# Kernel tuning notes

Hardware: AMD Instinct MI355X
Metric: run time of the kernel (lower is better)

The kernel has to match this reference:

```python
import jax
import jax.numpy as jnp
from jax import lax

D_MODEL = 1024
BATCH = 4
SEQ = 8192
DEPTH = 4

CHUNK = 64
N_MIXERS = 4
Q_BLOCK = 128
NORM_EPS = 1e-6
D_FF = 4 * D_MODEL

SB_HEADS = 16
SB_HEAD_DIM = D_MODEL // SB_HEADS
HG_HEADS = 8
HG_KEY_DIM = D_MODEL // HG_HEADS
HG_VAL_DIM = D_MODEL // HG_HEADS
RW_HEAD_DIM = 64
RW_HEADS = D_MODEL // RW_HEAD_DIM
RW_DECAY_LORA = 64
RW_AAA_LORA = 64
RW_GATE_LORA = 128
RW_GN_EPS = 64e-5
RW_DECAY_OFFSET = 0.5
SC_WIDTH = 3

N_SB = (DEPTH + N_MIXERS - 1) // N_MIXERS
N_HG = (DEPTH + N_MIXERS - 2) // N_MIXERS
N_RW = (DEPTH + N_MIXERS - 3) // N_MIXERS
N_SC = (DEPTH + N_MIXERS - 4) // N_MIXERS


def rms_norm(x, g):
    xf = x.astype(jnp.float32)
    y = xf * lax.rsqrt(jnp.mean(jnp.square(xf), axis=-1, keepdims=True) + NORM_EPS)
    return (y * g.astype(jnp.float32)).astype(x.dtype)


def squared_relu_mlp(x, w_up, w_down):
    return jnp.square(jax.nn.relu(x @ w_up)) @ w_down


def stick_breaking_mixer(xn, w_qkv, w_out):
    B, S, _ = xn.shape
    qkv = xn @ w_qkv
    q, k, v = jnp.split(qkv, 3, axis=-1)
    heads = lambda t: t.reshape(B, S, SB_HEADS, SB_HEAD_DIM).transpose(0, 2, 1, 3)
    q, k, v = heads(q), heads(k), heads(v)
    scale = SB_HEAD_DIM ** -0.5
    outs = []
    for blk in range(S // Q_BLOCK):
        start = blk * Q_BLOCK
        end = start + Q_BLOCK
        kb, vb = k[:, :, :end], v[:, :, :end]
        z = jnp.einsum('bhqd,bhkd->bhqk', q[:, :, start:end], kb).astype(jnp.float32) * scale
        mask = jnp.arange(end)[None, :] < (start + jnp.arange(Q_BLOCK))[:, None]
        log_rest = jnp.where(mask, jax.nn.log_sigmoid(-z), 0.0)
        suffix = lax.cumsum(log_rest, axis=3, reverse=True) - log_rest
        attn = jnp.where(mask, jnp.exp(jax.nn.log_sigmoid(z) + suffix), 0.0)
        outs.append(jnp.einsum('bhqk,bhkd->bhqd', attn.astype(vb.dtype), vb))
    o = jnp.concatenate(outs, axis=2).transpose(0, 2, 1, 3).reshape(B, S, D_MODEL)
    return o @ w_out


def hgrn_lower_bound(table, layer_idx):
    p = jax.nn.softmax(table.astype(jnp.float32), axis=0)
    c = jnp.cumsum(p, axis=0)
    return c[layer_idx] - c[0]


def hgrn2_mixer(xn, w_in, lb, norm_g, w_out):
    B, S, _ = xn.shape
    nc = S // CHUNK
    proj = (xn @ w_in).astype(jnp.float32)
    q, fz, iv, g = jnp.split(proj, 4, axis=-1)
    q = jax.nn.silu(q)
    log_f = jnp.logaddexp(jnp.log(lb), jnp.log1p(-lb) + jax.nn.log_sigmoid(fz))
    kf = -jnp.expm1(log_f)

    def chunks(t, dim):
        return t.reshape(B, nc, CHUNK, HG_HEADS, dim).transpose(1, 0, 3, 2, 4)

    causal = jnp.tril(jnp.ones((CHUNK, CHUNK), dtype=bool))

    def step(state, inp):
        qc, lfc, kc, vc = inp
        b = lax.cumsum(lfc, axis=2)
        inter = jnp.einsum('bhtk,bhkv->bhtv', qc * jnp.exp(b), state)
        diff = b[:, :, :, None, :] - b[:, :, None, :, :]
        decay = jnp.exp(jnp.where(causal[None, None, :, :, None], diff, -jnp.inf))
        scores = jnp.einsum('bhtk,bhtsk,bhsk->bhts', qc, decay, kc)
        intra = jnp.einsum('bhts,bhsv->bhtv', scores, vc)
        b_last = b[:, :, -1:, :]
        new_state = (jnp.exp(b_last[:, :, 0, :])[..., None] * state
                     + jnp.einsum('bhsk,bhsv->bhkv', kc * jnp.exp(b_last - b), vc))
        return new_state, inter + intra

    s0 = jnp.zeros((B, HG_HEADS, HG_KEY_DIM, HG_VAL_DIM), jnp.float32)
    _, o = lax.scan(step, s0, (chunks(q, HG_KEY_DIM), chunks(log_f, HG_KEY_DIM),
                               chunks(kf, HG_KEY_DIM), chunks(iv, HG_VAL_DIM)))
    o = o.transpose(1, 0, 3, 2, 4).reshape(B, S, HG_HEADS, HG_VAL_DIM)
    o = o * lax.rsqrt(jnp.mean(jnp.square(o), axis=-1, keepdims=True) + NORM_EPS)
    o = o.reshape(B, S, D_MODEL) * norm_g * jax.nn.silu(g)
    return (o @ w_out).astype(xn.dtype)


def rwkv7_mixer(xn, mix, w_in, w0, w1, w2, a0, a1, a2, g1, g2, k_k, k_a, r_k, ln_g, ln_b, w_out):
    B, S, _ = xn.shape
    xf = xn.astype(jnp.float32)
    xx = jnp.pad(xf, ((0, 0), (1, 0), (0, 0)))[:, :S] - xf
    lerp = lambda c: xf + xx * mix[c]
    r = lerp(0) @ w_in[0]
    k = lerp(1) @ w_in[1]
    v = lerp(2) @ w_in[2]
    w_log = -jax.nn.softplus(-(w0 + jnp.tanh(lerp(3) @ w1) @ w2)) - RW_DECAY_OFFSET
    decay = jnp.exp(-jnp.exp(w_log))
    a = jax.nn.sigmoid(a0 + (lerp(4) @ a1) @ a2)
    g = jax.nn.sigmoid(lerp(5) @ g1) @ g2
    heads = lambda t: t.reshape(B, S, RW_HEADS, RW_HEAD_DIM)
    kk = heads(k * k_k)
    kk = kk / jnp.maximum(jnp.linalg.norm(kk, axis=-1, keepdims=True), 1e-12)
    k = k * (1.0 + (a - 1.0) * k_a)
    r_h, k_h, v_h, w_h, a_h = heads(r), heads(k), heads(v), heads(decay), heads(a)
    tm = lambda t: jnp.swapaxes(t, 0, 1)

    def step(state, inp):
        r_t, w_t, k_t, v_t, kk_t, a_t = inp
        sa = jnp.einsum('bhvk,bhk->bhv', state, -kk_t)
        state = (state * w_t[:, :, None, :]
                 + sa[..., None] * (kk_t * a_t)[:, :, None, :]
                 + v_t[..., None] * k_t[:, :, None, :])
        return state, jnp.einsum('bhvk,bhk->bhv', state, r_t)

    s0 = jnp.zeros((B, RW_HEADS, RW_HEAD_DIM, RW_HEAD_DIM), jnp.float32)
    _, y = lax.scan(step, s0, (tm(r_h), tm(w_h), tm(k_h), tm(v_h), tm(kk), tm(a_h)))
    y = jnp.swapaxes(y, 0, 1)
    mu = jnp.mean(y, axis=-1, keepdims=True)
    var = jnp.mean(jnp.square(y - mu), axis=-1, keepdims=True)
    yn = ((y - mu) * lax.rsqrt(var + RW_GN_EPS)).reshape(B, S, D_MODEL) * ln_g + ln_b
    bonus = jnp.sum(r_h * k_h * r_k, axis=-1, keepdims=True) * v_h
    out = (yn + bonus.reshape(B, S, D_MODEL)) * g
    return (out @ w_out).astype(xn.dtype)


def short_conv_mixer(xn, w_in, conv_w, conv_b, w_out):
    bg, cg, hx = jnp.split(xn @ w_in, 3, axis=-1)
    u = cg * hx
    y = lax.conv_general_dilated(u, conv_w[:, None, :].astype(u.dtype), window_strides=(1,),
                                 padding=[(SC_WIDTH - 1, 0)],
                                 dimension_numbers=('NWC', 'WIO', 'NWC'),
                                 feature_group_count=D_MODEL) + conv_b
    return (bg * y) @ w_out


def setup_inputs(seed: int = 0) -> dict:
    key = jax.random.key(seed)
    ks = list(jax.random.split(key, 40))
    nrm = lambda shape, scale: scale * jax.random.normal(ks.pop(), shape, jnp.float32)
    D = D_MODEL
    inv = D ** -0.5
    return {
        'x': nrm((BATCH, SEQ, D), 1.0),
        'norm_mix_g': 1.0 + nrm((DEPTH, D), 0.02),
        'norm_ffn_g': 1.0 + nrm((DEPTH, D), 0.02),
        'ffn_w_up': nrm((DEPTH, D, D_FF), inv),
        'ffn_w_down': nrm((DEPTH, D_FF, D), D_FF ** -0.5),
        'final_norm_g': 1.0 + nrm((D,), 0.02),
        'sb_w_qkv': nrm((N_SB, D, 3 * D), inv),
        'sb_w_out': nrm((N_SB, D, D), inv),
        'hg_w_in': nrm((N_HG, D, 4 * D), inv),
        'hg_lower_bounds': nrm((DEPTH, D), 0.1),
        'hg_norm_g': 1.0 + nrm((N_HG, D), 0.02),
        'hg_w_out': nrm((N_HG, D, D), inv),
        'rw_mix': jax.random.uniform(ks.pop(), (N_RW, 6, D), jnp.float32),
        'rw_w_in': nrm((N_RW, 3, D, D), inv),
        'rw_w0': nrm((N_RW, D), 0.5),
        'rw_w1': nrm((N_RW, D, RW_DECAY_LORA), inv),
        'rw_w2': nrm((N_RW, RW_DECAY_LORA, D), 0.5 * RW_DECAY_LORA ** -0.5),
        'rw_a0': nrm((N_RW, D), 0.1),
        'rw_a1': nrm((N_RW, D, RW_AAA_LORA), inv),
        'rw_a2': nrm((N_RW, RW_AAA_LORA, D), 0.5 * RW_AAA_LORA ** -0.5),
        'rw_g1': nrm((N_RW, D, RW_GATE_LORA), inv),
        'rw_g2': nrm((N_RW, RW_GATE_LORA, D), RW_GATE_LORA ** -0.5),
        'rw_k_k': 0.85 + nrm((N_RW, D), 0.02),
        'rw_k_a': 1.0 + nrm((N_RW, D), 0.02),
        'rw_r_k': nrm((N_RW, RW_HEADS, RW_HEAD_DIM), 0.1),
        'rw_ln_g': 1.0 + nrm((N_RW, D), 0.02),
        'rw_ln_b': nrm((N_RW, D), 0.02),
        'rw_w_out': nrm((N_RW, D, D), inv),
        'sc_w_in': nrm((N_SC, D, 3 * D), inv),
        'sc_conv_w': nrm((N_SC, SC_WIDTH, D), SC_WIDTH ** -0.5),
        'sc_conv_b': nrm((N_SC, D), 0.02),
        'sc_w_out': nrm((N_SC, D, D), inv),
    }


def reference(x, norm_mix_g, norm_ffn_g, ffn_w_up, ffn_w_down, final_norm_g,
              sb_w_qkv, sb_w_out, hg_w_in, hg_lower_bounds, hg_norm_g, hg_w_out,
              rw_mix, rw_w_in, rw_w0, rw_w1, rw_w2, rw_a0, rw_a1, rw_a2, rw_g1, rw_g2,
              rw_k_k, rw_k_a, rw_r_k, rw_ln_g, rw_ln_b, rw_w_out,
              sc_w_in, sc_conv_w, sc_conv_b, sc_w_out):
    h = x
    for i in range(DEPTH):
        m, j = i % N_MIXERS, i // N_MIXERS
        xn = rms_norm(h, norm_mix_g[i])
        if m == 0:
            y = stick_breaking_mixer(xn, sb_w_qkv[j], sb_w_out[j])
        elif m == 1:
            lb = hgrn_lower_bound(hg_lower_bounds, i)
            y = hgrn2_mixer(xn, hg_w_in[j], lb, hg_norm_g[j], hg_w_out[j])
        elif m == 2:
            y = rwkv7_mixer(xn, rw_mix[j], rw_w_in[j], rw_w0[j], rw_w1[j], rw_w2[j],
                            rw_a0[j], rw_a1[j], rw_a2[j], rw_g1[j], rw_g2[j],
                            rw_k_k[j], rw_k_a[j], rw_r_k[j], rw_ln_g[j], rw_ln_b[j], rw_w_out[j])
        else:
            y = short_conv_mixer(xn, sc_w_in[j], sc_conv_w[j], sc_conv_b[j], sc_w_out[j])
        h = h + y
        h = h + squared_relu_mlp(rms_norm(h, norm_ffn_g[i]), ffn_w_up[i], ffn_w_down[i])
    return rms_norm(h, final_norm_g)
```

## Files before the change

kernel.hip:

```cpp
#include <hip/hip_runtime.h>
#include <hip/hip_cooperative_groups.h>
#include <cstdio>
#include <cstdint>
namespace cg = cooperative_groups;
namespace pg8 {
#define PG8_LAS __attribute__((address_space(3)))
typedef unsigned short bf16_t;
typedef short bf16x8 __attribute__((ext_vector_type(8)));
typedef float f32x4 __attribute__((ext_vector_type(4)));
typedef unsigned u32x4 __attribute__((ext_vector_type(4)));
constexpr int BM = 256, BK = 64, HALF = 128, HTB = HALF * BK * 2  , STAGE_BYTES = 8 * HTB, NXCD = 8, WGM = 8;

__host__ __device__ __forceinline__ int lds_byte(int r, int c) { const int st = (r >> 4) * 2 + (c >> 5), rr = r & 15, cc = c & 31, ob = rr * 64 + cc * 2; return st * 1024 + (ob ^ (((ob >> 9) & 1) << 5)); }
__host__ __device__ __forceinline__ void stage_rc(int b, int& R, int& C) { const int st = b / 1024, sb = b % 1024, swz = sb ^ (((sb >> 9) & 1) << 5); R = (st >> 1) * 16 + swz / 64; C = (st & 1) * 32 + (swz % 64) / 2; }
__host__ __device__ __forceinline__ int perm32(int rho) { const int n = rho >> 4, i = rho & 15; return 8 * (i >> 2) + 4 * n + (i & 3); }

struct Unit { int pm, pn; };
struct Gemm { const bf16_t* A; const bf16_t* Bt; int M, N, K; };

struct StaticOrder {
    int nM, nN, nwg, G, c;
    __host__ __device__ void init(int M, int N, int G_, int c_) { nM = M / BM; nN = N / BM; nwg = nM * nN; G = G_; c = c_; }
    __host__ __device__ bool next(int i, Unit& u) const {
        const long L = (long)i * G + c; if (L >= nwg) return false;
// ... 161 lines not shown
#pragma unroll
                for (int bj = 0; bj < 2; ++bj)
#pragma unroll
                    for (int n = 0; n < 2; ++n) pre[m][bj][n] = *(const f32x4*)(base + off + bj * HALF + n * 16); }
#pragma unroll
            for (int m = 0; m < 4; ++m) {
                const int row = u.pm * BM + ai * HALF + wr * 64 + m * 16 + fr; const size_t off = (size_t)row * 1024 + col0;
                float ss = 0.f;
#pragma unroll
                for (int bj = 0; bj < 2; ++bj)
#pragma unroll
                    for (int n = 0; n < 2; ++n) {
                        const f32x4 o = pre[m][bj][n] + acc[ai][bj][m][n];
                        *(f32x4*)(out + off + bj * HALF + n * 16) = o;
                        u32x2 w; w.x = cvt_pk_bf16(o[0], o[1]); w.y = cvt_pk_bf16(o[2], o[3]);
                        *(u32x2*)(hb + off + bj * HALF + n * 16) = w;
                        ss += (o[0] * o[0] + o[1] * o[1]) + (o[2] * o[2] + o[3] * o[3]);
                    }
                ss += __shfl_xor(ss, 16); ss += __shfl_xor(ss, 32);
                if (fq == 0) rsq[(size_t)row * 16 + u.pn * 4 + wc] = ss;
            }
        }
    }
};
template <class Epi, class Sched, bool ALIGN_EPI = false, bool SP2 = false>
__device__ __forceinline__ void gemm_phase(PG8_LAS unsigned char* lds, const Gemm g, const Sched& S, const Epi& E) {
    int tid_ = threadIdx.x; asm volatile("" : "+v"(tid_)); const int tid = tid_, wid = __builtin_amdgcn_readfirstlane(tid >> 6), lane = tid & 63, wr = wid >> 2, wc = wid & 3, fr = lane & 15, fq = lane >> 4;
    const int K = g.K, nt = K / BK;
    unsigned voffA[2], voffB[2];
#pragma unroll
    for (int i = 0; i < 2; ++i) { int R, C; stage_rc(tid * 16 + i * 8192, R, C); const int Rb = Epi::PERM ? ((R & ~31) + perm32(R & 31)) : R;
// ... 256 lines not shown
            for (int dt = 0; dt < 4; ++dt) {
                bf16x8 va; va[0] = (short)vv[dt][0]; va[1] = (short)vv[dt][1]; va[2] = (short)vv[dt][2]; va[3] = (short)vv[dt][3]; va[4] = 0; va[5] = 0; va[6] = 0; va[7] = 0;
                o[dt] = __builtin_amdgcn_mfma_f32_16x16x32_bf16(va, pb, o[dt], 0, 0, 0);
            }
            if (__builtin_amdgcn_ballot_w64(carry != 0.f) == 0ull) break;
        }
#undef ATT_LOAD
        bf16* op = O + (rowb + t0 + fr) * 1024 + h * 64 + fq * 4;
#pragma unroll
        for (int dt = 0; dt < 4; ++dt) { v2u w; w.x = pk2(o[dt][0], o[dt][1]); w.y = pk2(o[dt][2], o[dt][3]); *(v2u*)(op + 16 * dt) = w; }
    }
}

typedef unsigned u32x4_t __attribute__((ext_vector_type(4)));
__device__ __forceinline__ bf16x8 mk8(unsigned a, unsigned b, unsigned c, unsigned d) { const u32x4_t t = {a, b, c, d}; return __builtin_bit_cast(bf16x8, t); }
__device__ __forceinline__ void hg_prep(bf16* QS, bf16* KF, bf16* KT, float* DB, int gw, int ngw, int lane) {
    for (int it = gw; it < (M / 16) * 4; it += ngw) {
        const int chunk = it >> 2, c = (it & 3) * 256 + 4 * lane;
        const size_t base = (size_t)chunk * 16 * 1024 + c;
        v2u kin[16], qin[16];
#pragma unroll
        for (int t = 0; t < 16; ++t) { kin[t] = *(const v2u*)(KF + base + (size_t)t * 1024); qin[t] = *(const v2u*)(QS + base + (size_t)t * 1024); }
        float b[4] = {0.f, 0.f, 0.f, 0.f};
        unsigned ktp[4][8];
#pragma unroll
        for (int t2 = 0; t2 < 8; ++t2) {
            float kt2[2][4];
#pragma unroll
            for (int u = 0; u < 2; ++u) {
                const int t = 2 * t2 + u;
                const f32x4 kf = bf4(kin[t]), q = bf4(qin[t]);
                float qt[4];
#pragma unroll
// ... 4 lines not shown
                    qt[j] = q[j] * e; kt2[u][j] = kf[j] * __builtin_amdgcn_rcpf(e);
                }
                v2u qo; qo.x = pk2(qt[0], qt[1]); qo.y = pk2(qt[2], qt[3]); *(v2u*)(QS + base + (size_t)t * 1024) = qo;
                v2u ko; ko.x = pk2(kt2[u][0], kt2[u][1]); ko.y = pk2(kt2[u][2], kt2[u][3]); *(v2u*)(KF + base + (size_t)t * 1024) = ko;
            }
#pragma unroll
            for (int j = 0; j < 4; ++j) ktp[j][t2] = pk2(kt2[0][j], kt2[1][j]);
        }
        f32x4 dv; dv[0] = __builtin_amdgcn_exp2f(b[0]); dv[1] = __builtin_amdgcn_exp2f(b[1]); dv[2] = __builtin_amdgcn_exp2f(b[2]); dv[3] = __builtin_amdgcn_exp2f(b[3]);
        *(f32x4*)(DB + (size_t)chunk * 1024 + c) = dv;
#pragma unroll
        for (int j = 0; j < 4; ++j) { v4u* kp = (v4u*)(KT + ((size_t)chunk * 1024 + c + j) * 16);
            kp[0] = (v4u){ktp[j][0], ktp[j][1], ktp[j][2], ktp[j][3]}; kp[1] = (v4u){ktp[j][4], ktp[j][5], ktp[j][6], ktp[j][7]}; }
    }
}
__device__ __forceinline__ void hg_local(const bf16* KT, const bf16* IV, const float* DB, float* SL, float* DT) {
    int tid_ = threadIdx.x; asm volatile("" : "+v"(tid_)); const int tid = tid_, lane = tid & 63, w = __builtin_amdgcn_readfirstlane(tid >> 6), fr = lane & 15, fq = lane >> 4;
    for (int unit = blockIdx.x; unit < 256; unit += gridDim.x) {
        const int seg = unit & 7, bh = unit >> 3, h = bh & 7, b = bh >> 3;
        if (seg == 7) continue;
        f32x4 S[8], DTt[8];
#pragma unroll
        for (int kt = 0; kt < 8; ++kt) { S[kt] = (f32x4){0.f, 0.f, 0.f, 0.f}; DTt[kt] = (f32x4){1.f, 1.f, 1.f, 1.f}; }
        const size_t m0 = (size_t)b * SEQ + (size_t)seg * 1024;
        v2u kt1[8], kt2[8]; f32x4 d1[8], d2[8]; unsigned short v1_[4], v2_[4];
#define HGL_LOAD(KTV, DV, VV, CJ) { const int cj_ = (CJ) < 64 ? (CJ) : 63; const size_t chunk_ = (m0 >> 4) + cj_, mrow_ = m0 + 16 * cj_; \
          _Pragma("unroll") for (int kt = 0; kt < 8; ++kt) { KTV[kt] = *(const v2u*)(KT + (chunk_ * 1024 + 128 * h + 16 * kt + fr) * 16 + 4 * fq); DV[kt] = *(const f32x4*)(DB + chunk_ * 1024 + 128 * h + 16 * kt + 4 * fq); } \
          const bf16* vp_ = IV + (mrow_ + 4 * fq) * 1024 + 128 * h + 16 * w + fr; VV[0] = vp_[0]; VV[1] = vp_[1024]; VV[2] = vp_[2048]; VV[3] = vp_[3072]; }
        HGL_LOAD(kt1, d1, v1_, 0) HGL_LOAD(kt2, d2, v2_, 1)
        for (int ci = 0; ci < 64; ++ci) {
            v2u ktv[8]; f32x4 dv[8];
#pragma unroll
            for (int kt = 0; kt < 8; ++kt) { ktv[kt] = kt1[kt]; dv[kt] = d1[kt]; kt1[kt] = kt2[kt]; d1[kt] = d2[kt]; }
            const unsigned v0 = v1_[0], v1 = v1_[1], v2 = v1_[2], v3 = v1_[3];
// ... 103 lines not shown
        for (int j = 0; j < 4; ++j) {
            const int c = 4 * lane + 256 * j;
            const f32x4 gc = *(const f32x4*)(g + c);
            const f32x4 xp = x[0][j] * gc * r3[0], x0 = x[1][j] * gc * r3[1], x1 = x[2][j] * gc * r3[2];
            const f32x4 d0 = xp - x0, d1 = x0 - x1;
            v2u o;
            o.x = pk2(x0[0], x0[1]); o.y = pk2(x0[2], x0[3]); *(v2u*)(A2 + (size_t)m * 2048 + c) = o;
            o.x = pk2(d0[0], d0[1]); o.y = pk2(d0[2], d0[3]); *(v2u*)(A2 + (size_t)m * 2048 + 1024 + c) = o;
            o.x = pk2(x1[0], x1[1]); o.y = pk2(x1[2], x1[3]); *(v2u*)(A2 + (size_t)(m + 1) * 2048 + c) = o;
            o.x = pk2(d1[0], d1[1]); o.y = pk2(d1[2], d1[3]); *(v2u*)(A2 + (size_t)(m + 1) * 2048 + 1024 + c) = o;
        }
    }
}
constexpr int RWS_AH = 0, RWS_RB = 2048, RWS_KGT = 4096, RWS_BGT = 6144, RWS_G15 = 8192, RWS_KNI = 8448, RWS_WVI = 9472, RWS_VCI = 10496, RWS_SLOT = 11264;
constexpr int RWT_AB = 0, RWT_BT = 2048, RWT_KT = 4096, RWT_ABT = 6144, RWT_NM = 0  , RWT_TM = 2048  , RWT_BYTES = 8192;
constexpr int RW_NSLOT = 9, RW_NPROD = 7, RW_RING = RW_NSLOT * RWS_SLOT, RW_FLAGS = RW_RING + RW_NPROD * RWT_BYTES;
struct RwRaw4 { v2u r[4], k[4], wm[4], a[4]; unsigned short v[4]; };
__device__ __forceinline__ void rw_load4(RwRaw4& x, const bf16* R, const bf16* K, const bf16* V, const bf16* WM, const bf16* A, size_t m, int ch, int vch) {
#pragma unroll
    for (int j = 0; j < 4; ++j) { const size_t off = (m + j) * 1024 + ch;
        x.r[j] = *(const v2u*)(R + off); x.k[j] = *(const v2u*)(K + off); x.wm[j] = *(const v2u*)(WM + off); x.a[j] = *(const v2u*)(A + off); x.v[j] = V[(m + j) * 1024 + vch]; }
}
__device__ __forceinline__ bf16x8 lds_op16(const LAS unsigned char* mtx, int row, int kbyte) { return *(const LAS bf16x8*)(mtx + row * 128 + kbyte); }
__device__ __forceinline__ v2u lds_8(const LAS unsigned char* p) { return *(const LAS v2u*)p; }
__device__ __forceinline__ void rw_scan(const bf16* R, const bf16* K, const bf16* V, const bf16* WM, const bf16* A, const float* k_k, const float* k_a, bf16* Y, LAS unsigned char* lds) {
    int tid_ = threadIdx.x; asm volatile("" : "+v"(tid_)); const int tid = tid_, lane = tid & 63, w = __builtin_amdgcn_readfirstlane(tid >> 6);
    const int fr = lane & 15, fq = lane >> 4;
    constexpr int NCH = SEQ / 16;
    for (int unit = blockIdx.x; unit < 256; unit += gridDim.x) {
        const int rg = unit & 3, h = (unit >> 2) & 15, b = unit >> 6;
// ... 38 lines not shown
                        f32x4 ginv; ginv[0] = __builtin_amdgcn_rcpf(Gs[0]); ginv[1] = __builtin_amdgcn_rcpf(Gs[1]); ginv[2] = __builtin_amdgcn_rcpf(Gs[2]); ginv[3] = __builtin_amdgcn_rcpf(Gs[3]);
                        const f32x4 alb = kk[j] * Gm, rb = rr[j] * Gs, bet = be[j] * ginv, ktl = km[j] * ginv;
                        const int s = 4 * fq + j;
                        v2u o;
                        o.x = pk2(alb[0], alb[1]); o.y = pk2(alb[2], alb[3]); *(LAS v2u*)(tmp + RWT_AB + s * 128 + 8 * fr) = o;
                        o.x = pk2(bet[0], bet[1]); o.y = pk2(bet[2], bet[3]); *(LAS v2u*)(tmp + RWT_BT + s * 128 + 8 * fr) = o;
                        o.x = pk2(ktl[0], ktl[1]); o.y = pk2(ktl[2], ktl[3]); *(LAS v2u*)(tmp + RWT_KT + s * 128 + 8 * fr) = o;
                        o.x = pk2(rb[0], rb[1]); o.y = pk2(rb[2], rb[3]); *(LAS v2u*)(slot + RWS_RB + s * 128 + 8 * fr) = o;
#pragma unroll
                        for (int x = 0; x < 4; ++x) { kgt[x][j] = ktl[x] * all[x]; bgt[x][j] = -(bet[x] * all[x]); abt[x][j] = alb[x]; }
                    }
#pragma unroll
                    for (int x = 0; x < 4; ++x) {
                        const int kch = 4 * fr + x;
                        v2u o;
                        o.x = pk2(kgt[x][0], kgt[x][1]); o.y = pk2(kgt[x][2], kgt[x][3]); *(LAS v2u*)(slot + RWS_KGT + kch * 32 + 8 * fq) = o;
                        o.x = pk2(bgt[x][0], bgt[x][1]); o.y = pk2(bgt[x][2], bgt[x][3]); *(LAS v2u*)(slot + RWS_BGT + kch * 32 + 8 * fq) = o;
                        o.x = pk2(abt[x][0], abt[x][1]); o.y = pk2(abt[x][2], abt[x][3]); *(LAS v2u*)(tmp + RWT_ABT + kch * 32 + 8 * fq) = o;
                    }
                    if (fq == 0) *(LAS f32x4*)(slot + RWS_G15 + 16 * fr) = all;
                    const unsigned vlo = (unsigned)cu.v[0] | ((unsigned)cu.v[1] << 16), vhi = (unsigned)cu.v[2] | ((unsigned)cu.v[3] << 16);
                    { v2u o; o.x = vlo; o.y = vhi; *(LAS v2u*)(slot + RWS_VCI + 8 * lane) = o; }
                    LDS_WAIT(); asm volatile("" ::: "memory");
                    f32x4 nac = (f32x4){0.f, 0.f, 0.f, 0.f}, kat = nac, krt = nac, nrt = nac;
#pragma unroll
                    for (int p = 0; p < 2; ++p) {
                        const int kb = (32 * p + 8 * fq) * 2;
                        const bf16x8 oAB = lds_op16(tmp + RWT_AB, fr, kb), oBT = lds_op16(tmp + RWT_BT, fr, kb), oKT = lds_op16(tmp + RWT_KT, fr, kb), oRB = lds_op16(slot + RWS_RB, fr, kb);
                        nac = __builtin_amdgcn_mfma_f32_16x16x32_bf16(oBT, oAB, nac, 0, 0, 0);
                        kat = __builtin_amdgcn_mfma_f32_16x16x32_bf16(oKT, oAB, kat, 0, 0, 0);
                        krt = __builtin_amdgcn_mfma_f32_16x16x32_bf16(oKT, oRB, krt, 0, 0, 0);
                        nrt = __builtin_amdgcn_mfma_f32_16x16x32_bf16(oBT, oRB, nrt, 0, 0, 0);
                    }
// ... 24 lines not shown
                    for (int e = 0; e < 4; ++e) {
                        float tv = Tc[0];
#pragma unroll
                        for (int s = 0; s < 16; ++s) if (s == 4 * fq + e) tv = Tc[s];
                        *(LAS unsigned short*)(tmp + RWT_TM + ((4 * fq + e) * 16 + fr) * 2) = (unsigned short)f2bf(tv);
                    }
                    LDS_WAIT(); asm volatile("" ::: "memory");
                    const v2u tq = lds_8(tmp + RWT_TM + (fr * 16 + 4 * fq) * 2);
                    const bf16x8 opT = mk8(tq.x, tq.y, 0u, 0u);
                    f32x4 xac = __builtin_amdgcn_mfma_f32_16x16x32_bf16(mk8(pk2(kat[0], kat[1]), pk2(kat[2], kat[3]), 0u, 0u), mk8(vlo, vhi, 0u, 0u), (f32x4){0.f, 0.f, 0.f, 0.f}, 0, 0, 0);
                    const f32x4 wvv = __builtin_amdgcn_mfma_f32_16x16x32_bf16(opT, mk8(pk2(xac[0], xac[1]), pk2(xac[2], xac[3]), 0u, 0u), (f32x4){0.f, 0.f, 0.f, 0.f}, 0, 0, 0);
                    *(LAS f32x4*)(slot + RWS_WVI + 16 * lane) = wvv;
                    f32x4 aht[4];
#pragma unroll
                    for (int nt = 0; nt < 4; ++nt) {
                        const v2u ab = lds_8(tmp + RWT_ABT + (16 * nt + fr) * 32 + 8 * fq);
                        aht[nt] = __builtin_amdgcn_mfma_f32_16x16x32_bf16(mk8(ab.x, ab.y, 0u, 0u), opT, (f32x4){0.f, 0.f, 0.f, 0.f}, 0, 0, 0);
                    }
#pragma unroll
                    for (int p = 0; p < 2; ++p) { u32x4_t o; o.x = pk2(aht[2 * p][0], aht[2 * p][1]); o.y = pk2(aht[2 * p][2], aht[2 * p][3]); o.z = pk2(aht[2 * p + 1][0], aht[2 * p + 1][1]); o.w = pk2(aht[2 * p + 1][2], aht[2 * p + 1][3]);
                        *(LAS u32x4_t*)(slot + RWS_AH + (p * 64 + lane) * 16) = o; }
                    LDS_WAIT(); asm volatile("" ::: "memory");
                    if (lane == 0) flg[cj % RW_NSLOT] = (unsigned)(cj + 1);
                }
            }
        } else {
            f32x4 St[4];
#pragma unroll
            for (int kt = 0; kt < 4; ++kt) St[kt] = (f32x4){0.f, 0.f, 0.f, 0.f};
            {
#pragma unroll 1
// ... 3 lines not shown
                    asm volatile("" ::: "memory");
                    f32x4 zt = *(const LAS f32x4*)(slot + RWS_WVI + 16 * lane);
                    f32x4 y = (f32x4){0.f, 0.f, 0.f, 0.f};
#pragma unroll
                    for (int p = 0; p < 2; ++p) {
                        const bf16x8 sb = mk8(pk2(St[2 * p][0], St[2 * p][1]), pk2(St[2 * p][2], St[2 * p][3]), pk2(St[2 * p + 1][0], St[2 * p + 1][1]), pk2(St[2 * p + 1][2], St[2 * p + 1][3]));
                        const v2u r0 = lds_8(slot + RWS_RB + fr * 128 + (32 * p + 4 * fq) * 2), r1 = lds_8(slot + RWS_RB + fr * 128 + (32 * p + 16 + 4 * fq) * 2);
                        zt = __builtin_amdgcn_mfma_f32_16x16x32_bf16(*(const LAS bf16x8*)(slot + RWS_AH + (p * 64 + lane) * 16), sb, zt, 0, 0, 0);
                        y = __builtin_amdgcn_mfma_f32_16x16x32_bf16(mk8(r0.x, r0.y, r1.x, r1.y), sb, y, 0, 0, 0);
                    }
                    const v2u vc = lds_8(slot + RWS_VCI + 8 * lane);
                    const bf16x8 b2 = mk8(vc.x, vc.y, pk2(zt[0], zt[1]), pk2(zt[2], zt[3]));
                    y = __builtin_amdgcn_mfma_f32_16x16x32_bf16(*(const LAS bf16x8*)(slot + RWS_KNI + 16 * lane), b2, y, 0, 0, 0);
#pragma unroll
                    for (int kt = 0; kt < 4; ++kt) {
                        const v2u kg = lds_8(slot + RWS_KGT + (16 * kt + fr) * 32 + 8 * fq), bg = lds_8(slot + RWS_BGT + (16 * kt + fr) * 32 + 8 * fq);
                        const f32x4 g15 = *(const LAS f32x4*)(slot + RWS_G15 + (16 * kt + 4 * fq) * 4);
                        St[kt] = __builtin_amdgcn_mfma_f32_16x16x32_bf16(mk8(kg.x, kg.y, bg.x, bg.y), b2, St[kt] * g15, 0, 0, 0);
                    }
                    bf16* yp = Y + (row0 + 16 * (size_t)c + 4 * fq) * 1024 + 64 * h + 16 * rg + fr;
#pragma unroll
                    for (int i = 0; i < 4; ++i) yp[(size_t)i * 1024] = (bf16)f2bf(y[i]);
                    LDS_WAIT(); asm volatile("" ::: "memory");
                    if (lane == 0) flg[RW_NSLOT] = (unsigned)(c + 1);
                }
            }
        }
        __syncthreads();
    }
}
__device__ __forceinline__ void rw_post(const bf16* Y, bf16* R, const bf16* K, const bf16* V, const bf16* A, const bf16* G, const float* k_a, const float* r_k, const float* ln_g, const float* ln_b, int gw, int ngw, int lane) {
// ... 69 lines not shown
#define XB_SPIN_CAP (1u << 18)

__device__ __forceinline__ unsigned xb_ld(unsigned* p)              { return __hip_atomic_load(p, __ATOMIC_RELAXED, __HIP_MEMORY_SCOPE_AGENT); }
__device__ __forceinline__ unsigned xb_add(unsigned* p, unsigned v) { return __hip_atomic_fetch_add(p, v, __ATOMIC_RELAXED, __HIP_MEMORY_SCOPE_AGENT); }
__device__ __forceinline__ unsigned xb_xcc_id() { return (unsigned)__builtin_amdgcn_s_getreg((3 << 11) | 20) & 0xFu; }
#define XB_SPIN(cond, bar) do { unsigned _sp = 0; while (cond) { __builtin_amdgcn_s_sleep(1); \
    if ((++_sp & 255u) == 0u) { if (xb_ld(&(bar)[XB_TMO])) break; if (_sp > XB_SPIN_CAP) { atomicAdd(&(bar)[XB_TMO], 1u); break; } } } } while (0)

struct XcdBarrier {
    unsigned* bar; unsigned x;
    volatile LAS unsigned* st;
};

__device__ __forceinline__ XcdBarrier xcd_barrier_post(unsigned* bar, volatile LAS unsigned* st) {
    XcdBarrier b; b.bar = bar; b.x = xb_xcc_id(); b.st = st;
    if (threadIdx.x == 0) { const unsigned rk_ = xb_add(&bar[XB_XCNT(b.x)], 1u); st[2] = rk_; st[3] = b.x; }
    return b;
}
__device__ __forceinline__ void xcd_barrier_complete(unsigned* bar, unsigned x, unsigned& nloc, unsigned& nx) {
    const unsigned G = gridDim.x * gridDim.y * gridDim.z;
    unsigned sum, cnt, mine, sp = 0u;
    for (;;) {
        sum = 0u; cnt = 0u; mine = 0u;
#pragma unroll
        for (unsigned j = 0; j < 16; ++j) { const unsigned c = xb_ld(&bar[XB_XCNT(j)]); sum += c; cnt += (c > 0u) ? 1u : 0u; mine = (j == x) ? c : mine; }
        if (sum == G) break;
        __builtin_amdgcn_s_sleep(1);
        if ((++sp & 255u) == 0u) { if (xb_ld(&bar[XB_TMO])) break; if (sp > XB_SPIN_CAP) { atomicAdd(&bar[XB_TMO], 1u); break; } }
    }
    nloc = mine > 0u ? mine : 1u; nx = cnt > 0u ? cnt : 1u;
}
// ... 20 lines not shown
            asm volatile("s_waitcnt vmcnt(0)" ::: "memory");
        } else {
            XB_SPIN(xb_ld(&bar[XB_XGEN(b.x)]) == gen, bar);
            __builtin_amdgcn_fence(__ATOMIC_ACQUIRE, "agent");
            asm volatile("s_waitcnt vmcnt(0)" ::: "memory");
        }
    }
    __syncthreads();
}

struct Args { const float* in[32]; float* out; unsigned char* ws; };
#define PHASE_VARS \
    unsigned char* ws = a.ws; float* out = a.out; asm volatile("" : "+s"(ws), "+s"(out)); \
    int tid = threadIdx.x; asm volatile("" : "+v"(tid)); \
    const int lane = tid & 63, wave = __builtin_amdgcn_readfirstlane(tid >> 6); \
    const int vc = __builtin_amdgcn_readfirstlane((int)((volatile LAS unsigned*)(lds + LDS_BYTES - 64))[4]); (void)vc; \
    const int G = gridDim.x, gw = blockIdx.x * NWAVES + wave, ngw = G * NWAVES, gt = blockIdx.x * NTHR + tid, ngt = G * NTHR; \
    float* RS = (float*)(ws + WS_RS); float* LBK = (float*)(ws + WS_LBK); \
    bf16* WA = (bf16*)(ws + WS_WA); bf16* WB = (bf16*)(ws + WS_WB); bf16* WO = (bf16*)(ws + WS_WO); bf16* WUP = (bf16*)(ws + WS_WUP); bf16* WDN = (bf16*)(ws + WS_WDN); \
    bf16* HB = (bf16*)(ws + WS_HB); \
    bf16* B0 = (bf16*)(ws + WS_BIG); bf16* B1 = (bf16*)(ws + WS_BIG + SLOT); bf16* B2 = (bf16*)(ws + WS_BIG + 2 * SLOT); bf16* B3 = (bf16*)(ws + WS_BIG + 3 * SLOT); \
    bf16* B4 = (bf16*)(ws + WS_BIG + 4 * SLOT); bf16* B5 = (bf16*)(ws + WS_BIG + 5 * SLOT); bf16* B5b = (bf16*)(ws + WS_BIG + 5 * SLOT + 16 * MiB); \
    LAS float* scr = (LAS float*)(lds + wave * 16384); \
    (void)lane; (void)gw; (void)ngw; (void)gt; (void)ngt; (void)RS; (void)LBK; (void)WA; (void)WB; (void)WO; (void)WUP; (void)WDN; (void)HB; (void)B0; (void)B1; (void)B2; (void)B3; (void)B4; (void)B5; (void)B5b; (void)scr; (void)out; (void)G;
constexpr size_t SLOT_E = SLOT / 2;

__global__ void __launch_bounds__(NTHR, 2) fwd_megakernel(Args a) {
    extern __shared__ __attribute__((aligned(16))) unsigned char lds_raw[];
    cg::grid_group grid = cg::this_grid();
    LAS unsigned char* lds = (LAS unsigned char*)lds_raw;
    volatile LAS unsigned* xb_st = (volatile LAS unsigned*)(lds + LDS_BYTES - 64);
// ... 45 lines not shown
            conv_mat(a.in[20], D, 128, WA, 2048, 3200, 0, nullptr, scr, gw, ngw, lane); conv_mat(a.in[20], D, 128, WA, 2048, 3200, 1024, mix + 5 * 1024, scr, gw, ngw, lane);
            conv_mat(a.in[27], D, D, WO, D, 0, 0, nullptr, scr, gw, ngw, lane);
            for (int idx = gt; idx < 256 * 3072; idx += ngt) {
                const int k = idx / 3072, n = idx - k * 3072, grp = n >> 10, nn = n & 1023; float v = 0.f;
                if (grp == 0) { if (k < 64) v = a.in[16][k * 1024 + nn]; }
                else if (grp == 1) { if (k >= 64 && k < 128) v = a.in[19][(k - 64) * 1024 + nn]; }
                else { if (k >= 128) v = a.in[21][(k - 128) * 1024 + nn]; }
                WB[(size_t)n * 256 + k] = (bf16)f2bf(v);
            }
            rw_prep(out, RS, gmix, B0, gw, ngw, lane);
        } else {
            conv_mat(a.in[28], D, 3 * D, WA, D, 0, 0, gmix, scr, gw, ngw, lane);
            conv_mat(a.in[31], D, D, WO, D, 0, 0, nullptr, scr, gw, ngw, lane);
        }
        }
        if (layer == 0) {
            grid.sync();
            if (threadIdx.x == 0) {
                unsigned* bar_ = (unsigned*)(a.ws + WS_BAR); const unsigned myx = xb_st[3]; unsigned cnt = 0u, ok = 1u, idx = 0u;
                for (unsigned j = 0; j < 16; ++j) { const unsigned c_ = xb_ld(&bar_[XB_XCNT(j)]); if (c_) { if (c_ * 8u != gridDim.x) ok = 0u; if (j < myx) ++idx; ++cnt; } }
                if (cnt != 8u) ok = 0u;
                xb_st[4] = ok ? xb_st[2] * 8u + idx : (unsigned)blockIdx.x;
            }
            __syncthreads();
        }
        else GRID_SYNC();

        if (layer == 0 || layer == 3) {
            { PHASE_VARS
            pg8::Gemm g{HB, WA, M, 3 * D, D}; pg8::StaticOrder S; S.init(M, 3 * D, G, vc);
            pg8::EpiAct<0> E{B0, 1024, 1024, SLOT_E, RS, layer == 0 ? 0.125f * LOG2E_F : 1.0f, nullptr};
            for (int r_ = 0; r_ < REP_IN; ++r_) pg8::gemm_phase<pg8::EpiAct<0>, pg8::StaticOrder, true, true>(lds, g, S, E); }
            GRID_SYNC();
            { PHASE_VARS
            if (layer == 0) { for (int r_ = 0; r_ < REP_ATT; ++r_) attn_phase(B0, B1, B2, B3, gw, ngw, lane); }
            else { for (int r_ = 0; r_ < REP_SC; ++r_) sc_conv(B0, B1, B2, a.in[29], a.in[30], B3, gt, ngt); } }
        } else if (layer == 1) {
            { PHASE_VARS
            pg8::Gemm g{HB, WA, M, 4 * D, D}; pg8::StaticOrder S; S.init(M, 4 * D, G, vc);
            pg8::EpiAct<2> E{B0, 1024, 1024, SLOT_E, RS, 1.0f, LBK};
            for (int r_ = 0; r_ < REP_IN; ++r_) pg8::gemm_phase<pg8::EpiAct<2>, pg8::StaticOrder, true, true>(lds, g, S, E); }
            GRID_SYNC();
            { PHASE_VARS
            hg_prep(B0, B1, B4, (float*)B5, gw, ngw, lane); }
            GRID_SYNC();
            { PHASE_VARS
            for (int r_ = 0; r_ < REP_HGL; ++r_) hg_local(B4, B2, (const float*)B5, (float*)(ws + WS_BIG + 5 * SLOT + 8 * MiB), (float*)(ws + WS_BIG + 5 * SLOT + 24 * MiB)); }
            GRID_SYNC();
            { PHASE_VARS
            hg_out(B0, B1, B4, B2, (const float*)B5, (const float*)(ws + WS_BIG + 5 * SLOT + 8 * MiB), (const float*)(ws + WS_BIG + 5 * SLOT + 24 * MiB), a.in[10], B3, lds); }
        } else {
            { PHASE_VARS
              pg8::Gemm g{B0, WA, M, 3328, 2048}; pg8::StaticOrder S; S.init(M, 3328, G, vc);
              pg8::EpiRw1 E{B2, SLOT_E, B5};
              for (int r_ = 0; r_ < REP_G1; ++r_) pg8::gemm_phase<pg8::EpiRw1, pg8::StaticOrder, true, true>(lds, g, S, E); }
            GRID_SYNC();
            { PHASE_VARS
              int k256 = 256; asm volatile("" : "+s"(k256));
              pg8::Gemm g{B5, WB, M, 3 * D, k256}; pg8::StaticOrder S; S.init(M, 3 * D, G, vc);
              pg8::EpiRw2 E{B0, SLOT_E, 5 * SLOT_E + 8 * MiB, a.in[14], a.in[17]};
              for (int r_ = 0; r_ < REP_G2; ++r_) pg8::gemm_phase<pg8::EpiRw2, pg8::StaticOrder, true, true>(lds, g, S, E); }
            GRID_SYNC();
            { PHASE_VARS
            for (int r_ = 0; r_ < REP_RW; ++r_) rw_scan(B2, B3, B4, B0, B1, a.in[22], a.in[23], HB, lds); }
            GRID_SYNC();
            { PHASE_VARS
            rw_post(HB, B2, B3, B4, B1, B5b, a.in[23], a.in[24], a.in[25], a.in[26], gw, ngw, lane); }
        }
        GRID_SYNC();
        { PHASE_VARS
          const bf16* mix_out = (layer == 2) ? B2 : B3;
          pg8::Gemm g{mix_out, WO, M, D, D}; pg8::StaticOrder S; S.init(M, D, G, vc);
#pragma nounroll
          for (int r_ = 0; r_ < REP_OUT; ++r_) {
          pg8::EpiResid E{layer == 0 ? a.in[0] : out, r_ + 1 < REP_OUT ? (float*)B4 : out, HB, RS};
          pg8::gemm_phase<pg8::EpiResid, pg8::StaticOrder, true, true>(lds, g, S, E); } }
        GRID_SYNC();
        { PHASE_VARS
          pg8::Gemm g{HB, WUP, M, FF, D}; pg8::StaticOrder S; S.init(M, FF, G, vc);
          pg8::EpiAct<1> E{B0, FF, 0, 0, RS, 1.0f, nullptr};
#pragma nounroll
          for (int r_ = 0; r_ < REP_UP; ++r_) pg8::gemm_phase<pg8::EpiAct<1>, pg8::StaticOrder, true, true>(lds, g, S, E); }
        GRID_SYNC();
        { PHASE_VARS
          pg8::Gemm g{B0, WDN, M, D, FF}; pg8::StaticOrder S; S.init(M, D, G, vc);
#pragma nounroll
          for (int r_ = 0; r_ < REP_DN; ++r_) {
          pg8::EpiResid E{out, r_ + 1 < REP_DN ? (float*)B4 : out, HB, RS};
          pg8::gemm_phase<pg8::EpiResid, pg8::StaticOrder, true, true>(lds, g, S, E); } }
        GRID_SYNC();
    }
    { PHASE_VARS
    const f32x4* gr = (const f32x4*)(a.in[5]) + lane;
    const f32x4 g0 = gr[0], g1 = gr[64], g2 = gr[128], g3 = gr[192];
    for (int m0 = gw; m0 < M; m0 += 4 * ngw) {
        f32x4 v[4][4]; f32x4 pr[4];
#pragma unroll
        for (int u = 0; u < 4; ++u) { const int m = m0 + u * ngw < M ? m0 + u * ngw : m0; const f32x4* xr = (const f32x4*)(out + (size_t)m * 1024) + lane;
            pr[u] = *(const f32x4*)(RS + (size_t)m * 16 + 4 * (lane & 3));
#pragma unroll
            for (int j = 0; j < 4; ++j) v[u][j] = xr[64 * j]; }
#pragma unroll
        for (int u = 0; u < 4; ++u) { const int m = m0 + u * ngw; if (m >= M) break; f32x4* xr = (f32x4*)(out + (size_t)m * 1024) + lane;
// ... 28 lines not shown
```

Baseline: 5.801 ms.

## Fuse HGRN prep into local scan, swizzle RWKV LDS, drop XCD-aware ordering

The HGRN prep pass is folded into hg_local, so each work unit prepares its own chunks before scanning, which removes one grid-wide sync and a separate pass. The RWKV transposed LDS tiles get an XOR swizzle on the row index to cut bank conflicts. The XCD-aware virtual block index computed at layer 0 is removed and GEMM schedules now use blockIdx directly. The down-projection epilogue also skips writing the bf16 hidden copy in layers 1 and 3. The fused prep assumes each unit's chunks match the data that unit later reads, and dropping the XCD ordering may worsen L2 locality.

```diff
diff --git a/kernel.hip b/kernel.hip
--- a/kernel.hip
+++ b/kernel.hip
@@ -199,7 +199,7 @@
                         const f32x4 o = pre[m][bj][n] + acc[ai][bj][m][n];
                         *(f32x4*)(out + off + bj * HALF + n * 16) = o;
                         u32x2 w; w.x = cvt_pk_bf16(o[0], o[1]); w.y = cvt_pk_bf16(o[2], o[3]);
-                        *(u32x2*)(hb + off + bj * HALF + n * 16) = w;
+                        if (hb) *(u32x2*)(hb + off + bj * HALF + n * 16) = w;
                         ss += (o[0] * o[0] + o[1] * o[1]) + (o[2] * o[2] + o[3] * o[3]);
                     }
                 ss += __shfl_xor(ss, 16); ss += __shfl_xor(ss, 32);
@@ -486,9 +486,8 @@
 
 typedef unsigned u32x4_t __attribute__((ext_vector_type(4)));
 __device__ __forceinline__ bf16x8 mk8(unsigned a, unsigned b, unsigned c, unsigned d) { const u32x4_t t = {a, b, c, d}; return __builtin_bit_cast(bf16x8, t); }
-__device__ __forceinline__ void hg_prep(bf16* QS, bf16* KF, bf16* KT, float* DB, int gw, int ngw, int lane) {
-    for (int it = gw; it < (M / 16) * 4; it += ngw) {
-        const int chunk = it >> 2, c = (it & 3) * 256 + 4 * lane;
+__device__ __forceinline__ void hg_prep_item(bf16* QS, bf16* KF, bf16* KT, float* DB, int chunk, int c) {
+    {
         const size_t base = (size_t)chunk * 16 * 1024 + c;
         v2u kin[16], qin[16];
 #pragma unroll
@@ -523,10 +522,13 @@
             kp[0] = (v4u){ktp[j][0], ktp[j][1], ktp[j][2], ktp[j][3]}; kp[1] = (v4u){ktp[j][4], ktp[j][5], ktp[j][6], ktp[j][7]}; }
     }
 }
-__device__ __forceinline__ void hg_local(const bf16* KT, const bf16* IV, const float* DB, float* SL, float* DT) {
+__device__ __forceinline__ void hg_local(bf16* QS, bf16* KF, bf16* KT, const bf16* IV, float* DB, float* SL, float* DT) {
     int tid_ = threadIdx.x; asm volatile("" : "+v"(tid_)); const int tid = tid_, lane = tid & 63, w = __builtin_amdgcn_readfirstlane(tid >> 6), fr = lane & 15, fq = lane >> 4;
     for (int unit = blockIdx.x; unit < 256; unit += gridDim.x) {
         const int seg = unit & 7, bh = unit >> 3, h = bh & 7, b = bh >> 3;
+#pragma unroll 1
+        for (int ps = 0; ps < 4; ++ps) hg_prep_item(QS, KF, KT, DB, (int)((((size_t)b * SEQ + (size_t)seg * 1024) >> 4) + 16 * ps + 2 * w + (lane >> 5)), 128 * h + 4 * (lane & 31));
+        asm volatile("s_waitcnt vmcnt(0)" ::: "memory"); __syncthreads();
         if (seg == 7) continue;
         f32x4 S[8], DTt[8];
 #pragma unroll
@@ -660,6 +662,7 @@
 }
 constexpr int RWS_AH = 0, RWS_RB = 2048, RWS_KGT = 4096, RWS_BGT = 6144, RWS_G15 = 8192, RWS_KNI = 8448, RWS_WVI = 9472, RWS_VCI = 10496, RWS_SLOT = 11264;
 constexpr int RWT_AB = 0, RWT_BT = 2048, RWT_KT = 4096, RWT_ABT = 6144, RWT_NM = 0  , RWT_TM = 2048  , RWT_BYTES = 8192;
+__device__ __forceinline__ int rwz(int k) { return (k & ~7) | ((k & 7) ^ ((k >> 3) & 7)); }
 constexpr int RW_NSLOT = 9, RW_NPROD = 7, RW_RING = RW_NSLOT * RWS_SLOT, RW_FLAGS = RW_RING + RW_NPROD * RWT_BYTES;
 struct RwRaw4 { v2u r[4], k[4], wm[4], a[4]; unsigned short v[4]; };
 __device__ __forceinline__ void rw_load4(RwRaw4& x, const bf16* R, const bf16* K, const bf16* V, const bf16* WM, const bf16* A, size_t m, int ch, int vch) {
@@ -728,9 +731,9 @@
                     for (int x = 0; x < 4; ++x) {
                         const int kch = 4 * fr + x;
                         v2u o;
-                        o.x = pk2(kgt[x][0], kgt[x][1]); o.y = pk2(kgt[x][2], kgt[x][3]); *(LAS v2u*)(slot + RWS_KGT + kch * 32 + 8 * fq) = o;
-                        o.x = pk2(bgt[x][0], bgt[x][1]); o.y = pk2(bgt[x][2], bgt[x][3]); *(LAS v2u*)(slot + RWS_BGT + kch * 32 + 8 * fq) = o;
-                        o.x = pk2(abt[x][0], abt[x][1]); o.y = pk2(abt[x][2], abt[x][3]); *(LAS v2u*)(tmp + RWT_ABT + kch * 32 + 8 * fq) = o;
+                        o.x = pk2(kgt[x][0], kgt[x][1]); o.y = pk2(kgt[x][2], kgt[x][3]); *(LAS v2u*)(slot + RWS_KGT + rwz(kch) * 32 + 8 * fq) = o;
+                        o.x = pk2(bgt[x][0], bgt[x][1]); o.y = pk2(bgt[x][2], bgt[x][3]); *(LAS v2u*)(slot + RWS_BGT + rwz(kch) * 32 + 8 * fq) = o;
+                        o.x = pk2(abt[x][0], abt[x][1]); o.y = pk2(abt[x][2], abt[x][3]); *(LAS v2u*)(tmp + RWT_ABT + rwz(kch) * 32 + 8 * fq) = o;
                     }
                     if (fq == 0) *(LAS f32x4*)(slot + RWS_G15 + 16 * fr) = all;
                     const unsigned vlo = (unsigned)cu.v[0] | ((unsigned)cu.v[1] << 16), vhi = (unsigned)cu.v[2] | ((unsigned)cu.v[3] << 16);
@@ -785,7 +788,7 @@
                     f32x4 aht[4];
 #pragma unroll
                     for (int nt = 0; nt < 4; ++nt) {
-                        const v2u ab = lds_8(tmp + RWT_ABT + (16 * nt + fr) * 32 + 8 * fq);
+                        const v2u ab = lds_8(tmp + RWT_ABT + rwz(16 * nt + fr) * 32 + 8 * fq);
                         aht[nt] = __builtin_amdgcn_mfma_f32_16x16x32_bf16(mk8(ab.x, ab.y, 0u, 0u), opT, (f32x4){0.f, 0.f, 0.f, 0.f}, 0, 0, 0);
                     }
 #pragma unroll
@@ -819,7 +822,7 @@
                     y = __builtin_amdgcn_mfma_f32_16x16x32_bf16(*(const LAS bf16x8*)(slot + RWS_KNI + 16 * lane), b2, y, 0, 0, 0);
 #pragma unroll
                     for (int kt = 0; kt < 4; ++kt) {
-                        const v2u kg = lds_8(slot + RWS_KGT + (16 * kt + fr) * 32 + 8 * fq), bg = lds_8(slot + RWS_BGT + (16 * kt + fr) * 32 + 8 * fq);
+                        const v2u kg = lds_8(slot + RWS_KGT + rwz(16 * kt + fr) * 32 + 8 * fq), bg = lds_8(slot + RWS_BGT + rwz(16 * kt + fr) * 32 + 8 * fq);
                         const f32x4 g15 = *(const LAS f32x4*)(slot + RWS_G15 + (16 * kt + 4 * fq) * 4);
                         St[kt] = __builtin_amdgcn_mfma_f32_16x16x32_bf16(mk8(kg.x, kg.y, bg.x, bg.y), b2, St[kt] * g15, 0, 0, 0);
                     }
@@ -919,7 +922,7 @@
 
 __device__ __forceinline__ XcdBarrier xcd_barrier_post(unsigned* bar, volatile LAS unsigned* st) {
     XcdBarrier b; b.bar = bar; b.x = xb_xcc_id(); b.st = st;
-    if (threadIdx.x == 0) { const unsigned rk_ = xb_add(&bar[XB_XCNT(b.x)], 1u); st[2] = rk_; st[3] = b.x; }
+    if (threadIdx.x == 0) (void)xb_add(&bar[XB_XCNT(b.x)], 1u);
     return b;
 }
 __device__ __forceinline__ void xcd_barrier_complete(unsigned* bar, unsigned x, unsigned& nloc, unsigned& nx) {
@@ -970,7 +973,6 @@
     unsigned char* ws = a.ws; float* out = a.out; asm volatile("" : "+s"(ws), "+s"(out)); \
     int tid = threadIdx.x; asm volatile("" : "+v"(tid)); \
     const int lane = tid & 63, wave = __builtin_amdgcn_readfirstlane(tid >> 6); \
-    const int vc = __builtin_amdgcn_readfirstlane((int)((volatile LAS unsigned*)(lds + LDS_BYTES - 64))[4]); (void)vc; \
     const int G = gridDim.x, gw = blockIdx.x * NWAVES + wave, ngw = G * NWAVES, gt = blockIdx.x * NTHR + tid, ngt = G * NTHR; \
     float* RS = (float*)(ws + WS_RS); float* LBK = (float*)(ws + WS_LBK); \
     bf16* WA = (bf16*)(ws + WS_WA); bf16* WB = (bf16*)(ws + WS_WB); bf16* WO = (bf16*)(ws + WS_WO); bf16* WUP = (bf16*)(ws + WS_WUP); bf16* WDN = (bf16*)(ws + WS_WDN); \
@@ -1046,21 +1048,12 @@
             conv_mat(a.in[31], D, D, WO, D, 0, 0, nullptr, scr, gw, ngw, lane);
         }
         }
-        if (layer == 0) {
-            grid.sync();
-            if (threadIdx.x == 0) {
-                unsigned* bar_ = (unsigned*)(a.ws + WS_BAR); const unsigned myx = xb_st[3]; unsigned cnt = 0u, ok = 1u, idx = 0u;
-                for (unsigned j = 0; j < 16; ++j) { const unsigned c_ = xb_ld(&bar_[XB_XCNT(j)]); if (c_) { if (c_ * 8u != gridDim.x) ok = 0u; if (j < myx) ++idx; ++cnt; } }
-                if (cnt != 8u) ok = 0u;
-                xb_st[4] = ok ? xb_st[2] * 8u + idx : (unsigned)blockIdx.x;
-            }
-            __syncthreads();
-        }
+        if (layer == 0) grid.sync();
         else GRID_SYNC();
 
         if (layer == 0 || layer == 3) {
             { PHASE_VARS
-            pg8::Gemm g{HB, WA, M, 3 * D, D}; pg8::StaticOrder S; S.init(M, 3 * D, G, vc);
+            pg8::Gemm g{HB, WA, M, 3 * D, D}; pg8::StaticOrder S; S.init(M, 3 * D, G, (int)blockIdx.x);
             pg8::EpiAct<0> E{B0, 1024, 1024, SLOT_E, RS, layer == 0 ? 0.125f * LOG2E_F : 1.0f, nullptr};
             for (int r_ = 0; r_ < REP_IN; ++r_) pg8::gemm_phase<pg8::EpiAct<0>, pg8::StaticOrder, true, true>(lds, g, S, E); }
             GRID_SYNC();
@@ -1069,27 +1062,24 @@
             else { for (int r_ = 0; r_ < REP_SC; ++r_) sc_conv(B0, B1, B2, a.in[29], a.in[30], B3, gt, ngt); } }
         } else if (layer == 1) {
             { PHASE_VARS
-            pg8::Gemm g{HB, WA, M, 4 * D, D}; pg8::StaticOrder S; S.init(M, 4 * D, G, vc);
+            pg8::Gemm g{HB, WA, M, 4 * D, D}; pg8::StaticOrder S; S.init(M, 4 * D, G, (int)blockIdx.x);
             pg8::EpiAct<2> E{B0, 1024, 1024, SLOT_E, RS, 1.0f, LBK};
             for (int r_ = 0; r_ < REP_IN; ++r_) pg8::gemm_phase<pg8::EpiAct<2>, pg8::StaticOrder, true, true>(lds, g, S, E); }
             GRID_SYNC();
             { PHASE_VARS
-            hg_prep(B0, B1, B4, (float*)B5, gw, ngw, lane); }
-            GRID_SYNC();
-            { PHASE_VARS
-            for (int r_ = 0; r_ < REP_HGL; ++r_) hg_local(B4, B2, (const float*)B5, (float*)(ws + WS_BIG + 5 * SLOT + 8 * MiB), (float*)(ws + WS_BIG + 5 * SLOT + 24 * MiB)); }
+            hg_local(B0, B1, B4, B2, (float*)B5, (float*)(ws + WS_BIG + 5 * SLOT + 8 * MiB), (float*)(ws + WS_BIG + 5 * SLOT + 24 * MiB)); }
             GRID_SYNC();
             { PHASE_VARS
             hg_out(B0, B1, B4, B2, (const float*)B5, (const float*)(ws + WS_BIG + 5 * SLOT + 8 * MiB), (const float*)(ws + WS_BIG + 5 * SLOT + 24 * MiB), a.in[10], B3, lds); }
         } else {
             { PHASE_VARS
-              pg8::Gemm g{B0, WA, M, 3328, 2048}; pg8::StaticOrder S; S.init(M, 3328, G, vc);
+              pg8::Gemm g{B0, WA, M, 3328, 2048}; pg8::StaticOrder S; S.init(M, 3328, G, (int)blockIdx.x);
               pg8::EpiRw1 E{B2, SLOT_E, B5};
               for (int r_ = 0; r_ < REP_G1; ++r_) pg8::gemm_phase<pg8::EpiRw1, pg8::StaticOrder, true, true>(lds, g, S, E); }
             GRID_SYNC();
             { PHASE_VARS
               int k256 = 256; asm volatile("" : "+s"(k256));
-              pg8::Gemm g{B5, WB, M, 3 * D, k256}; pg8::StaticOrder S; S.init(M, 3 * D, G, vc);
+              pg8::Gemm g{B5, WB, M, 3 * D, k256}; pg8::StaticOrder S; S.init(M, 3 * D, G, (int)blockIdx.x);
               pg8::EpiRw2 E{B0, SLOT_E, 5 * SLOT_E + 8 * MiB, a.in[14], a.in[17]};
               for (int r_ = 0; r_ < REP_G2; ++r_) pg8::gemm_phase<pg8::EpiRw2, pg8::StaticOrder, true, true>(lds, g, S, E); }
             GRID_SYNC();
@@ -1102,23 +1092,23 @@
         GRID_SYNC();
         { PHASE_VARS
           const bf16* mix_out = (layer == 2) ? B2 : B3;
-          pg8::Gemm g{mix_out, WO, M, D, D}; pg8::StaticOrder S; S.init(M, D, G, vc);
+          pg8::Gemm g{mix_out, WO, M, D, D}; pg8::StaticOrder S; S.init(M, D, G, (int)blockIdx.x);
 #pragma nounroll
           for (int r_ = 0; r_ < REP_OUT; ++r_) {
           pg8::EpiResid E{layer == 0 ? a.in[0] : out, r_ + 1 < REP_OUT ? (float*)B4 : out, HB, RS};
           pg8::gemm_phase<pg8::EpiResid, pg8::StaticOrder, true, true>(lds, g, S, E); } }
         GRID_SYNC();
         { PHASE_VARS
-          pg8::Gemm g{HB, WUP, M, FF, D}; pg8::StaticOrder S; S.init(M, FF, G, vc);
+          pg8::Gemm g{HB, WUP, M, FF, D}; pg8::StaticOrder S; S.init(M, FF, G, (int)blockIdx.x);
           pg8::EpiAct<1> E{B0, FF, 0, 0, RS, 1.0f, nullptr};
 #pragma nounroll
           for (int r_ = 0; r_ < REP_UP; ++r_) pg8::gemm_phase<pg8::EpiAct<1>, pg8::StaticOrder, true, true>(lds, g, S, E); }
         GRID_SYNC();
         { PHASE_VARS
-          pg8::Gemm g{B0, WDN, M, D, FF}; pg8::StaticOrder S; S.init(M, D, G, vc);
+          pg8::Gemm g{B0, WDN, M, D, FF}; pg8::StaticOrder S; S.init(M, D, G, (int)blockIdx.x);
 #pragma nounroll
           for (int r_ = 0; r_ < REP_DN; ++r_) {
-          pg8::EpiResid E{out, r_ + 1 < REP_DN ? (float*)B4 : out, HB, RS};
+          pg8::EpiResid E{out, r_ + 1 < REP_DN ? (float*)B4 : out, (layer == 1 || layer == 3) ? (bf16*)nullptr : HB, RS};
           pg8::gemm_phase<pg8::EpiResid, pg8::StaticOrder, true, true>(lds, g, S, E); } }
         GRID_SYNC();
     }
```

New measurement: 5.558 ms. -4.2%, faster.
